# Optimization experiments

Measured on AMD Instinct MI355X. Metric: run time of the kernel, lower is better.

## Reference

```python
"""Hybrid streaming-encoder block (1 layer): adaLN-conditioned sandwich-normed
single mixer sub-layer whose mixing width is split into two parallel head groups,
(A) gated linear attention (GLA, chunked, chunk-causal) and (B) multi-head latent
attention (DeepSeek-V3 MLA, low-rank q / kv with decoupled rotary key,
block-causal chunk mask). Both groups read the same normalised + modulated input
through ONE combined input projection, each branch is SiLU-gated (Mamba style),
and the concatenated head-group outputs go through ONE output projection.

Inputs:  x (BATCH, SEQ, D_MODEL) f32, c (BATCH, D_MODEL) f32,
         positions (BATCH, SEQ) int32 (absolute stream positions, for rotary)
Output:  (BATCH, SEQ, D_MODEL)
"""
import jax, jax.numpy as jnp
from jax import lax
import numpy as np

D_MODEL = 4096
BATCH = 1
SEQ = 8192
DEPTH = 1

CHUNK = 64
Q_BLOCK = 128

D_MIX = D_MODEL
GLA_WIDTH = D_MIX // 2
GLA_HEADS = 16
GLA_DV = GLA_WIDTH // GLA_HEADS
GLA_DK = GLA_DV // 2
GLA_GATE_RANK = 16
GLA_GATE_TAU = 16.0

MLA_WIDTH = D_MIX - GLA_WIDTH
MLA_HEADS = 16
MLA_DV = MLA_WIDTH // MLA_HEADS
MLA_DN = 128
MLA_DR = 64
MLA_Q_RANK = 1536
MLA_KV_RANK = 512
ROPE_THETA = 10000.0

IN_SPLITS = (
    GLA_HEADS * GLA_DK,
    GLA_HEADS * GLA_DK,
    GLA_WIDTH,
    GLA_GATE_RANK,
    GLA_WIDTH,
    MLA_Q_RANK,
    MLA_KV_RANK,
    MLA_DR,
    MLA_WIDTH,
)
IN_WIDTH = sum(IN_SPLITS)

EPS = 1e-6


def rms_norm(t, g):
    tf = t.astype(jnp.float32)
    y = tf * lax.rsqrt(jnp.mean(tf * tf, axis=-1, keepdims=True) + EPS)
    return (y * g.astype(jnp.float32)).astype(t.dtype)


def apply_rope(t, cos, sin):
    tf = t.astype(jnp.float32)
    t1, t2 = jnp.split(tf, 2, axis=-1)
    return jnp.concatenate([t1 * cos - t2 * sin, t2 * cos + t1 * sin], axis=-1).astype(t.dtype)


def gla_chunk_causal(q, k, v, log_a):
    """Chunked gated linear attention, chunk-causal.
    q, k, log_a: (B,S,H,DK); v: (B,S,H,DV). Every frame of chunk n reads the
    gated state at the end of chunk n:
      S_n = diag(prod_{r in n} a_r) S_{n-1} + sum_{s in n} (k_s * prod_{r>s, r in n} a_r)^T v_s
      o_t = q_t S_n.
    """
    B, S, H, DK = q.shape
    DV = v.shape[-1]
    N = S // CHUNK
    f32 = jnp.float32
    qc = q.reshape(B, N, CHUNK, H, DK).astype(f32)
    kc = k.reshape(B, N, CHUNK, H, DK).astype(f32)
    vc = v.reshape(B, N, CHUNK, H, DV).astype(f32)
    la = log_a.reshape(B, N, CHUNK, H, DK).astype(f32)
    lcum = jnp.cumsum(la, axis=2)
    ltot = lcum[:, :, -1]
    k_dec = kc * jnp.exp(ltot[:, :, None] - lcum)
    q_dec = qc * jnp.exp(ltot)[:, :, None]
    scores = jnp.einsum('bnchd,bnshd->bnhcs', qc, k_dec)
    o_intra = jnp.einsum('bnhcs,bnshv->bnchv', scores, vc)
    kv = jnp.einsum('bnshd,bnshv->bnhdv', k_dec, vc)

    def step(state, inp):
        decay, kv_n = inp
        return decay[..., None] * state + kv_n, state

    s0 = jnp.zeros((B, H, DK, DV), f32)
    _, s_before = lax.scan(step, s0, (jnp.exp(ltot).swapaxes(0, 1), kv.swapaxes(0, 1)))
    s_before = s_before.swapaxes(0, 1)
    o_inter = jnp.einsum('bnchd,bnhdv->bnchv', q_dec, s_before)
    return (o_intra + o_inter).reshape(B, S, H, DV).astype(v.dtype)


def mla_chunk_causal(q_nope, q_rope, k_nope, k_rope, v):
    """Softmax attention with decoupled rotary key, block-causal chunk mask,
    swept over query blocks of Q_BLOCK.
    q_nope, k_nope: (B,S,H,DN); q_rope: (B,S,H,DR); k_rope: (B,S,DR); v: (B,S,H,DV)
    """
    B, S, H, DN = q_nope.shape
    DR = q_rope.shape[-1]
    nb = S // Q_BLOCK
    scale = (DN + DR) ** -0.5
    key_chunk = jnp.arange(S) // CHUNK

    def block(args):
        qn, qr, i = args
        s = (jnp.einsum('bqhd,bkhd->bhqk', qn, k_nope)
             + jnp.einsum('bqhr,bkr->bhqk', qr, k_rope)).astype(jnp.float32) * scale
        q_chunk = (i * Q_BLOCK + jnp.arange(Q_BLOCK)) // CHUNK
        mask = key_chunk[None, :] <= q_chunk[:, None]
        s = jnp.where(mask[None, None], s, -jnp.inf)
        p = jax.nn.softmax(s, axis=-1).astype(v.dtype)
        return jnp.einsum('bhqk,bkhv->bqhv', p, v)

    qn_b = q_nope.reshape(B, nb, Q_BLOCK, H, DN).swapaxes(0, 1)
    qr_b = q_rope.reshape(B, nb, Q_BLOCK, H, DR).swapaxes(0, 1)
    out = lax.map(block, (qn_b, qr_b, jnp.arange(nb)))
    return out.swapaxes(0, 1).reshape(B, S, H, v.shape[-1])


def setup_inputs(seed: int = 0) -> dict:
    key = jax.random.key(seed)
    ks = jax.random.split(key, 20)
    f32 = jnp.float32
    nrm = lambda k, shape, s: jax.random.normal(k, shape, f32) * s
    x = nrm(ks[0], (BATCH, SEQ, D_MODEL), 1.0)
    c = nrm(ks[1], (BATCH, D_MODEL), 1.0)
    offset = jax.random.randint(ks[2], (BATCH, 1), 0, 4096, dtype=jnp.int32)
    positions = (offset + jnp.arange(SEQ, dtype=jnp.int32)[None, :]).astype(jnp.int32)
    w_ada = nrm(ks[3], (D_MODEL, 3 * D_MODEL), 0.5 * D_MODEL ** -0.5)
    b_ada = nrm(ks[4], (3 * D_MODEL,), 0.01)
    g_pre = 1.0 + nrm(ks[5], (D_MODEL,), 0.02)
    g_post = 1.0 + nrm(ks[6], (D_MODEL,), 0.02)
    w_in = nrm(ks[7], (D_MODEL, IN_WIDTH), D_MODEL ** -0.5)
    w_alpha_up = nrm(ks[8], (GLA_GATE_RANK, GLA_HEADS * GLA_DK), GLA_GATE_RANK ** -0.5)
    b_alpha = nrm(ks[9], (GLA_HEADS * GLA_DK,), 0.1)
    g_gla_out = 1.0 + nrm(ks[10], (GLA_DV,), 0.02)
    g_q_norm = 1.0 + nrm(ks[11], (MLA_Q_RANK,), 0.02)
    w_uq = nrm(ks[12], (MLA_Q_RANK, MLA_HEADS * (MLA_DN + MLA_DR)), MLA_Q_RANK ** -0.5)
    g_kv_norm = 1.0 + nrm(ks[13], (MLA_KV_RANK,), 0.02)
    w_ukv = nrm(ks[14], (MLA_KV_RANK, MLA_HEADS * (MLA_DN + MLA_DV)), MLA_KV_RANK ** -0.5)
    w_out = nrm(ks[15], (D_MIX, D_MODEL), D_MIX ** -0.5)
    return {"x": x, "c": c, "positions": positions, "w_ada": w_ada, "b_ada": b_ada,
            "g_pre": g_pre, "g_post": g_post, "w_in": w_in, "w_alpha_up": w_alpha_up,
            "b_alpha": b_alpha, "g_gla_out": g_gla_out, "g_q_norm": g_q_norm, "w_uq": w_uq,
            "g_kv_norm": g_kv_norm, "w_ukv": w_ukv, "w_out": w_out}


def reference(x, c, positions, w_ada, b_ada, g_pre, g_post, w_in, w_alpha_up, b_alpha,
              g_gla_out, g_q_norm, w_uq, g_kv_norm, w_ukv, w_out):
    B, S, D = x.shape
    half = MLA_DR // 2
    inv_freq = ROPE_THETA ** (-jnp.arange(half, dtype=jnp.float32) / half)
    ang = positions.astype(jnp.float32)[..., None] * inv_freq
    cos, sin = jnp.cos(ang), jnp.sin(ang)
    offsets = [int(o) for o in np.cumsum(IN_SPLITS)[:-1]]

    for _ in range(DEPTH):
        mod = jax.nn.silu(c) @ w_ada + b_ada
        shift, scale, gate = jnp.split(mod, 3, axis=-1)
        h = rms_norm(x, g_pre) * (1.0 + scale[:, None]) + shift[:, None]

        proj = h @ w_in
        (g_q, g_k, g_v, g_alr, g_gate,
         m_cq, m_ckv, m_kr, m_gate) = jnp.split(proj, offsets, axis=-1)

        q_a = g_q.reshape(B, S, GLA_HEADS, GLA_DK) * (GLA_DK ** -0.5)
        k_a = g_k.reshape(B, S, GLA_HEADS, GLA_DK)
        v_a = g_v.reshape(B, S, GLA_HEADS, GLA_DV)
        log_a = jax.nn.log_sigmoid((g_alr @ w_alpha_up + b_alpha).astype(jnp.float32)) / GLA_GATE_TAU
        log_a = log_a.reshape(B, S, GLA_HEADS, GLA_DK)
        o_a = gla_chunk_causal(q_a, k_a, v_a, log_a)
        o_a = rms_norm(o_a, g_gla_out).reshape(B, S, GLA_WIDTH) * jax.nn.silu(g_gate)

        q_b = (rms_norm(m_cq, g_q_norm) @ w_uq).reshape(B, S, MLA_HEADS, MLA_DN + MLA_DR)
        q_nope, q_rope = q_b[..., :MLA_DN], q_b[..., MLA_DN:]
        q_rope = apply_rope(q_rope, cos[:, :, None, :], sin[:, :, None, :])
        kv_b = (rms_norm(m_ckv, g_kv_norm) @ w_ukv).reshape(B, S, MLA_HEADS, MLA_DN + MLA_DV)
        k_nope, v_b = kv_b[..., :MLA_DN], kv_b[..., MLA_DN:]
        k_rope = apply_rope(m_kr, cos, sin)
        o_b = mla_chunk_causal(q_nope, q_rope, k_nope, k_rope, v_b)
        o_b = o_b.reshape(B, S, MLA_WIDTH) * jax.nn.silu(m_gate)

        mix = jnp.concatenate([o_a, o_b], axis=-1) @ w_out
        x = x + gate[:, None] * rms_norm(mix, g_post)
    return x
```

## Files before the change

kernel.hip:

```cpp
#include <hip/hip_runtime.h>
#include <cstdio>
#include <cstdint>

typedef unsigned short bf16_t;
typedef short bf16x8 __attribute__((ext_vector_type(8)));
typedef float f32x4 __attribute__((ext_vector_type(4)));
typedef float f32x2 __attribute__((ext_vector_type(2)));
typedef unsigned u32x4 __attribute__((ext_vector_type(4)));
typedef unsigned u32x2 __attribute__((ext_vector_type(2)));

constexpr int S = 8192, DM = 4096, NT = 512, NWAVES = 8;
constexpr int IN_WIDTH = 10320, NPROJ = 10240, NTHIN = 80;
constexpr int PC_GQ = 0, PC_GK = 1024, PC_GV = 2048, PC_GGATE = 4096, PC_MCQ = 6144, PC_MCKV = 7680, PC_MGATE = 8192;
constexpr int NQ = 3072, NKV = 4096, QRANK = 1536, KVRANK = 512;
constexpr int NCH = 128, GH = 16;
constexpr float EPS = 1e-6f;
constexpr float C2 = 0.07216878364870322f * 1.4426950408889634f;

constexpr size_t MiB = 1u << 20;
constexpr size_t WS_CTL = 0, CTL_ZERO_BYTES = 256 * 1024, WS_MODP = 1 * MiB, WS_ROPE = 2 * MiB, WS_SSQQ = 4 * MiB, WS_SSQKV = 5 * MiB, WS_SSQMIX = 6 * MiB, WS_DECAY = 8 * MiB, WS_THIN = 9 * MiB,
                 WS_KR = 12 * MiB, WS_WTALL = 16 * MiB, WS_WTUQ = 97 * MiB, WS_WTUKV = 106 * MiB, WS_WTOUT = 110 * MiB, WS_H = 142 * MiB, WS_PROJ = 206 * MiB,
                 WS_Q = 366 * MiB, WS_KV = 414 * MiB, WS_KVN = 478 * MiB, WS_SN = 542 * MiB, WS_MIXIN = 574 * MiB, WS_MIX = 142 * MiB  , WS_END = 638 * MiB;
constexpr int CW_BAR = 4096;

// ... 202 lines not shown
            PG8_LDA(At, 1, 1); PG8_STAGE(PG8_SB(1, 0), b3, voffB); PG8_STAGE(PG8_SB(1, 1), b3 + hstepB, voffB); PG8_STAGE(PG8_SA(1, 0), a3, voffA);
            PG8_WAIT_V(8); PG8_WAIT_L(0); PG8_BAR; PG8_MMA(1, 0, At, B0); PG8_MMA(1, 1, At, B1); PG8_BAR; PG8_SCHED;
            } else {
            PG8_LDB(B0, 0, 0); PG8_SCHED; PG8_LDA(At, 0, 0); PG8_STAGE(PG8_SA(1, 1), a1 + hstepA, voffA);
            PG8_WAIT_L(8); PG8_BAR; PG8_WAIT_L(0); PG8_MMA(0, 0, At, B0); PG8_BAR; PG8_SCHED;
            PG8_LDB(B1, 0, 1); PG8_STAGE(PG8_SB(0, 0), b2, voffB);
            PG8_BAR; PG8_WAIT_L(0); PG8_MMA(0, 1, At, B1); PG8_BAR;
            PG8_LDA(At, 0, 1); PG8_STAGE(PG8_SA(0, 0), a2, voffA);
            PG8_BAR; PG8_WAIT_L(0); PG8_MMA(1, 0, At, B0); PG8_BAR; PG8_SCHED;
            PG8_STAGE(PG8_SB(0, 1), b2 + hstepB, voffB);
            PG8_WAIT_V(6); PG8_BAR; PG8_MMA(1, 1, At, B1); PG8_BAR;
            PG8_LDB(B0, 1, 0); PG8_SCHED; PG8_LDA(At, 1, 0); PG8_STAGE(PG8_SA(0, 1), a2 + hstepA, voffA);
            PG8_WAIT_L(8); PG8_BAR; PG8_WAIT_L(0); PG8_MMA(0, 0, At, B0); PG8_BAR; PG8_SCHED;
            PG8_LDB(B1, 1, 1); PG8_STAGE(PG8_SB(1, 0), b3, voffB);
            PG8_BAR; PG8_WAIT_L(0); PG8_MMA(0, 1, At, B1); PG8_BAR;
            PG8_LDA(At, 1, 1); PG8_STAGE(PG8_SA(1, 0), a3, voffA);
            PG8_BAR; PG8_WAIT_L(0); PG8_MMA(1, 0, At, B0); PG8_BAR; PG8_SCHED;
            PG8_STAGE(PG8_SB(1, 1), b3 + hstepB, voffB);
            PG8_WAIT_V(6); PG8_BAR; PG8_MMA(1, 1, At, B1); PG8_BAR;
            }
        }
        if constexpr (ALIGN_EPI) { if (wr == 0) PG8_BAR; }
        if constexpr (!Epi::AFTER_DRAIN) { E(acc, cur, wr, wc, fr, fq); S.done(cur); }
        if (!has_next) break;
#pragma unroll
        for (int a = 0; a < 2; ++a)
#pragma unroll
            for (int b = 0; b < 2; ++b)
#pragma unroll
                for (int m = 0; m < 4; ++m)
#pragma unroll
                    for (int n = 0; n < 2; ++n) acc[a][b][m][n] = (f32x4){0.f, 0.f, 0.f, 0.f};
        cur = nxt; cA = nA; cB = nB; ++ui;
        if constexpr (ALIGN_EPI) { if (wr == 1) PG8_BAR; }
    }
    PG8_WAIT_V(0);
    if constexpr (!ALIGN_EPI) { if (wr == 0) PG8_BAR; }
    PG8_BAR;
    if constexpr (Epi::AFTER_DRAIN) { E.fused(acc, cur, wr, wc, fr, fq, lds, wid, lane); S.done(cur); }
#undef PG8_SA
#undef PG8_SB
#undef PG8_STAGE
#undef PG8_LDA
#undef PG8_LDB
#undef PG8_MMA
#undef PG8_WAIT_V
#undef PG8_WAIT_L
#undef PG8_BAR
#undef PG8_SCHED
}
}


#define GAS __attribute__((address_space(1)))
#define LAS __attribute__((address_space(3)))
typedef GAS unsigned gu32;
#define RLX_AGENT __ATOMIC_RELAXED, __HIP_MEMORY_SCOPE_AGENT
constexpr int RING_BYTES = 131072;
constexpr int LDSCTL_OFF = RING_BYTES, MISC_OFF = LDSCTL_OFF + 320;
constexpr int LDS_BYTES = 147456;
#ifndef CUT_MASK
#define CUT_MASK 0x00
#endif
constexpr int N_PHASES = 8;

#define XB_TMO      128
#define XB_XCNT(j)  (256  + 64 * (j))
#define XB_XSUB(j)  (1280 + 64 * (j))
#define XB_XGEN(j)  (2304 + 64 * (j))
#define XB_TOP      3328
#define XB_TOPGEN   3392
#define XCD_BAR_WORDS 3456
#define XB_SPIN_CAP (1u << 22)

__device__ __forceinline__ unsigned xb_ld(unsigned* p)              { return __hip_atomic_load(p, __ATOMIC_RELAXED, __HIP_MEMORY_SCOPE_AGENT); }
__device__ __forceinline__ unsigned xb_add(unsigned* p, unsigned v) { return __hip_atomic_fetch_add(p, v, __ATOMIC_RELAXED, __HIP_MEMORY_SCOPE_AGENT); }
__device__ __forceinline__ unsigned xb_xcc_id() { return (unsigned)__builtin_amdgcn_s_getreg((3 << 11) | 20) & 0xFu; }
#define XB_SPIN(cond, bar) do { unsigned _sp = 0; while (cond) { __builtin_amdgcn_s_sleep(1); \
    if ((++_sp & 255u) == 0u) { if (xb_ld(&(bar)[XB_TMO])) break; if (_sp > XB_SPIN_CAP) { atomicAdd(&(bar)[XB_TMO], 1u); break; } } } } while (0)

struct XcdBarrier {
    unsigned* bar; unsigned x;
    volatile LAS unsigned* st;
};

__device__ __forceinline__ XcdBarrier xcd_barrier_post(unsigned* bar, volatile LAS unsigned* st) {
    XcdBarrier b; b.bar = bar; b.x = xb_xcc_id(); b.st = st;
    if (threadIdx.x == 0) (void)xb_add(&bar[XB_XCNT(b.x)], 1u);
    return b;
}
__device__ __forceinline__ void xcd_barrier_complete(unsigned* bar, unsigned x, unsigned& nloc, unsigned& nx) {
    const unsigned G = gridDim.x * gridDim.y * gridDim.z;
    unsigned sum, cnt, mine, sp = 0u;
    for (;;) {
        sum = 0u; cnt = 0u; mine = 0u;
#pragma unroll
        for (unsigned j = 0; j < 16; ++j) { const unsigned c = xb_ld(&bar[XB_XCNT(j)]); sum += c; cnt += (c > 0u) ? 1u : 0u; mine = (j == x) ? c : mine; }
        if (sum == G) break;
        __builtin_amdgcn_s_sleep(1);
        if ((++sp & 255u) == 0u) { if (xb_ld(&bar[XB_TMO])) break; if (sp > XB_SPIN_CAP) { atomicAdd(&bar[XB_TMO], 1u); break; } }
    }
    nloc = mine > 0u ? mine : 1u; nx = cnt > 0u ? cnt : 1u;
}

__device__ __forceinline__ void xcd_barrier(const XcdBarrier& b) {
    asm volatile("s_waitcnt vmcnt(0)" ::: "memory");
    __syncthreads();
    if (threadIdx.x == 0) {
        unsigned* bar = b.bar;
        __builtin_amdgcn_s_waitcnt(0);
        unsigned nloc = b.st[0], nx = b.st[1];
        if (nloc == 0u) { xcd_barrier_complete(bar, b.x, nloc, nx); b.st[0] = nloc; b.st[1] = nx; }
        const unsigned old = xb_add(&bar[XB_XSUB(b.x)], 1u);
        const unsigned gen = old / nloc;
        if (old + 1u == (gen + 1u) * nloc) {
            __builtin_amdgcn_fence(__ATOMIC_RELEASE, "agent");
            asm volatile("s_waitcnt vmcnt(0)" ::: "memory");
            const unsigned og = xb_add(&bar[XB_TOP], 1u);
            const unsigned tg = og / nx;
            if (og + 1u == (tg + 1u) * nx) xb_add(&bar[XB_TOPGEN], 1u);
            else XB_SPIN(xb_ld(&bar[XB_TOPGEN]) == tg, bar);
            __builtin_amdgcn_fence(__ATOMIC_ACQUIRE, "agent");
            xb_add(&bar[XB_XGEN(b.x)], 1u);
            asm volatile("s_waitcnt vmcnt(0)" ::: "memory");
        } else {
            XB_SPIN(xb_ld(&bar[XB_XGEN(b.x)]) == gen, bar);
            __builtin_amdgcn_fence(__ATOMIC_ACQUIRE, "agent");
            asm volatile("s_waitcnt vmcnt(0)" ::: "memory");
        }
    }
    __syncthreads();
}


enum { TM_IN = 0, TM_UQ = 1, TM_UKV = 2, TM_OUT = 3 };
__device__ __forceinline__ int dst_row(int mode, int n) {
    if (mode == TM_IN) {
        if (n < 4096) return n;
        if (n < 4112) return NPROJ + (n - 4096);
        if (n < 6160) return PC_GGATE + (n - 4112);
        if (n < 7696) return PC_MCQ + (n - 6160);
        if (n < 8208) return PC_MCKV + (n - 7696);
        if (n < 8272) { const int p = n - 8208; return NPROJ + 16 + 2 * (p & 31) + (p >> 5); }
        return PC_MGATE + (n - 8272);
    } else if (mode == TM_UQ) {
        const int h = n / 192, d = n % 192;
        if (d < 128) return h * 128 + d;
        const int p = d - 128; return 2048 + h * 64 + 2 * (p & 31) + (p >> 5);
    } else if (mode == TM_UKV) {
        const int h = n / 256, d = n % 256;
        return d < 128 ? h * 128 + d : 2048 + h * 128 + (d - 128);
    } else return n;
}
struct TrMat { const float* W; bf16_t* WT; const float* rowscale; int K, N, mode, nblk; };
__device__ __forceinline__ void tr_load(const TrMat& t, int item, int lane, f32x4 (&v)[16]) {
    const int kb = item / t.nblk, nb = item - kb * t.nblk, k0 = 64 * kb, n0 = 64 * nb, c = lane & 15, rp = lane >> 4;
    const bool ok = n0 + 4 * c < t.N;
    const float* p = t.W + (size_t)(k0 + 2 * rp) * t.N + n0 + 4 * c;
#pragma unroll
    for (int i = 0; i < 8; ++i)
#pragma unroll
        for (int j = 0; j < 2; ++j) v[2 * i + j] = ok ? __builtin_nontemporal_load((const f32x4*)(p + (size_t)(8 * i + j) * t.N)) : (f32x4){0.f, 0.f, 0.f, 0.f};
}
__device__ __forceinline__ unsigned cvtpk_rne(float lo, float hi) { unsigned r; asm volatile("v_cvt_pk_bf16_f32 %0, %1, %2" : "=v"(r) : "v"(lo), "v"(hi)); return r; }
__device__ __forceinline__ void tr_store(const TrMat& t, int item, int lane, const f32x4 (&v)[16], float* scrf) {
    unsigned* scr = (unsigned*)scrf;
    const int kb = item / t.nblk, nb = item - kb * t.nblk, k0 = 64 * kb, n0 = 64 * nb, c = lane & 15, rp = lane >> 4;
    const float cs = (t.mode == TM_IN && n0 < 1024) ? 0.125f : 1.f;
#pragma unroll
    for (int i = 0; i < 8; ++i) { const int kk = 2 * rp + 8 * i; const float s0 = (t.rowscale ? t.rowscale[k0 + kk] : 1.f) * cs, s1 = (t.rowscale ? t.rowscale[k0 + kk + 1] : 1.f) * cs;
        unsigned* d = scr + (rp + 4 * i) * 65 + 4 * c;
        d[0] = cvtpk_rne(v[2 * i][0] * s0, v[2 * i + 1][0] * s1); d[1] = cvtpk_rne(v[2 * i][1] * s0, v[2 * i + 1][1] * s1);
        d[2] = cvtpk_rne(v[2 * i][2] * s0, v[2 * i + 1][2] * s1); d[3] = cvtpk_rne(v[2 * i][3] * s0, v[2 * i + 1][3] * s1); }
    __builtin_amdgcn_s_waitcnt(0xC07F); asm volatile("" ::: "memory");
    const int q = lane & 7, nr = lane >> 3;
#pragma unroll
    for (int j = 0; j < 8; ++j) { const int n = nr + 8 * j; const unsigned* s = scr + (4 * q) * 65 + n;
        if (n0 + n < t.N) { u32x4 o; o.x = s[0]; o.y = s[65]; o.z = s[130]; o.w = s[195];
            *(u32x4*)(t.WT + (size_t)dst_row(t.mode, n0 + n) * t.K + k0 + 8 * q) = o; } }
    __builtin_amdgcn_s_waitcnt(0xC07F); asm volatile("" ::: "memory");
}
__device__ __forceinline__ float mod_at(const float* __restrict__ MODP, const float* __restrict__ b_ada, int j) {
    float v = b_ada[j];
#pragma unroll
    for (int s = 0; s < 16; ++s) v += MODP[(size_t)s * 12288 + j];
    return v;
}
__device__ __forceinline__ f32x2 cos_sin_f32arg(float ang) {
    const double a = (double)ang;
    const double n = __builtin_rint(a * 0.63661977236758134308);
    double r = __builtin_fma(-n, 1.57079632679489655800e+00, a); r = __builtin_fma(-n, 6.12323399573676603587e-17, r);
    const double r2 = r * r;
    const double sn = r + r * r2 * (-1.0 / 6 + r2 * (1.0 / 120 + r2 * (-1.0 / 5040 + r2 * (1.0 / 362880 + r2 * (-1.0 / 39916800)))));
    const double cs = 1.0 + r2 * (-0.5 + r2 * (1.0 / 24 + r2 * (-1.0 / 720 + r2 * (1.0 / 40320 + r2 * (-1.0 / 3628800 + r2 * (1.0 / 479001600))))));
    const int q = ((int)(long long)n) & 3;
    double co, si;
    if (q == 0) { co = cs; si = sn; } else if (q == 1) { co = -sn; si = cs; } else if (q == 2) { co = -cs; si = -sn; } else { co = sn; si = -cs; }
    return (f32x2){(float)co, (float)si};
}
struct P0Args { const float *w_in, *w_uq, *w_ukv, *w_out, *g_qn, *g_kvn, *c, *w_ada; const int* pos; bf16_t *WTALL, *WTUQ, *WTUKV, *WTOUT; float* MODP; f32x2* ROPE; };
__device__ __forceinline__ void p0_prologue(const P0Args& a, float* ldsf, int vcu, int G) {
    const int tid = threadIdx.x, wave = tid >> 6, lane = tid & 63;
    float* scr = ldsf + wave * (64 * 33); float* sc = ldsf + 8 * 64 * 33;
    for (int i = tid; i < DM; i += NT) sc[i] = silu_f(a.c[i]);
    __syncthreads();
    const int gw = vcu * NWAVES + wave, NGW = G * NWAVES;
    if (G == 256) {
        const int s = vcu >> 4, cset = vcu & 15, kb = s * 256 + wave * 32;
        const float* wp = a.w_ada + (size_t)kb * 12288 + cset * 768 + 4 * lane;
        f32x4 acc0 = {0.f, 0.f, 0.f, 0.f}, acc1 = acc0, acc2 = acc0;
#pragma unroll 8
        for (int k = 0; k < 32; ++k) { const float av = sc[kb + k]; const f32x4* rp = (const f32x4*)(wp + (size_t)k * 12288);
            const f32x4 w0 = __builtin_nontemporal_load(rp), w1 = __builtin_nontemporal_load(rp + 64), w2 = __builtin_nontemporal_load(rp + 128);
            acc0 += av * w0; acc1 += av * w1; acc2 += av * w2; }
        float* red = ldsf + wave * 768 + 4 * lane;
        *(f32x4*)red = acc0; *(f32x4*)(red + 256) = acc1; *(f32x4*)(red + 512) = acc2;
        __syncthreads();
        for (int e = tid; e < 768; e += NT) { float t = 0.f;
#pragma unroll
            for (int w = 0; w < 8; ++w) t += ldsf[w * 768 + e];
            a.MODP[(size_t)s * 12288 + cset * 768 + e] = t; }
        __syncthreads();
    } else
    for (int task = gw; task < 96 * 16; task += NGW) {
        const int g = task % 96, s = task / 96, k0 = s * 256;
        const float* wp = a.w_ada + (size_t)k0 * 12288 + g * 128 + 2 * lane;
        f32x2 acc = {0.f, 0.f};
#pragma unroll 16
        for (int k = 0; k < 256; ++k) { const f32x2 w = __builtin_nontemporal_load((const f32x2*)(wp + (size_t)k * 12288)); const float av = sc[k0 + k]; acc.x += av * w.x; acc.y += av * w.y; }
        *(f32x2*)(a.MODP + (size_t)s * 12288 + g * 128 + 2 * lane) = acc;
    }
    constexpr int I_IN = (DM / 64) * ((IN_WIDTH + 63) / 64), I_UQ = (QRANK / 64) * (NQ / 64), I_UKV = (KVRANK / 64) * (NKV / 64), I_OUT = (DM / 64) * (DM / 64), I_ALL = I_IN + I_UQ + I_UKV + I_OUT;
    const TrMat mIN{a.w_in, a.WTALL, nullptr, DM, IN_WIDTH, TM_IN, (IN_WIDTH + 63) / 64}, mUQ{a.w_uq, a.WTUQ, a.g_qn, QRANK, NQ, TM_UQ, NQ / 64},
                mUKV{a.w_ukv, a.WTUKV, a.g_kvn, KVRANK, NKV, TM_UKV, NKV / 64}, mOUT{a.w_out, a.WTOUT, nullptr, DM, DM, TM_OUT, DM / 64};
#define TR_PICK(it_, M_, r_) do { r_ = (it_); if (r_ < I_IN) M_ = mIN; else { r_ -= I_IN; if (r_ < I_UQ) M_ = mUQ; else { r_ -= I_UQ; if (r_ < I_UKV) M_ = mUKV; else { r_ -= I_UKV; M_ = mOUT; } } } } while (0)
    { int it = (G == 256) ? gw : (gw + NGW - (96 * 16) % NGW) % NGW; f32x4 v[16], vn[16]; TrMat M = mIN, Mn = mIN; int r = 0, rn = 0;
      if (it < I_ALL) { TR_PICK(it, M, r); tr_load(M, r, lane, v); }
      while (it < I_ALL) { const int nxt = it + NGW;
          if (nxt < I_ALL) { TR_PICK(nxt, Mn, rn); tr_load(Mn, rn, lane, vn); }
          tr_store(M, r, lane, v, scr);
#pragma unroll
          for (int i = 0; i < 16; ++i) v[i] = vn[i];
          M = Mn; r = rn; it = nxt; } }
#undef TR_PICK
    for (int idx = vcu * NT + tid; idx < S * 32; idx += G * NT) {
        const int s = idx >> 5, i = idx & 31;
        const float inv_freq = powf(10000.0f, -(float)i / 32.0f);
        a.ROPE[idx] = cos_sin_f32arg((float)a.pos[s] * inv_freq);
    }
}
__device__ __forceinline__ void p1_hnorm(const float* __restrict__ x, const float* __restrict__ g_pre, const float* __restrict__ MODP, const float* __restrict__ b_ada, bf16_t* __restrict__ H, float* ldsf, int vcu, int G) {
    float* tA = ldsf; float* tB = ldsf + DM;
    { float sh[8], sc[8];
#pragma unroll
      for (int j = 0; j < 8; ++j) { sh[j] = b_ada[threadIdx.x + NT * j]; sc[j] = b_ada[DM + threadIdx.x + NT * j]; }
#pragma unroll 4
      for (int s = 0; s < 16; ++s) { const float* mp = MODP + (size_t)s * 12288 + threadIdx.x;
#pragma unroll
          for (int j = 0; j < 8; ++j) { sh[j] += mp[NT * j]; sc[j] += mp[DM + NT * j]; } }
#pragma unroll
      for (int j = 0; j < 8; ++j) { const int c = threadIdx.x + NT * j; tA[c] = g_pre[c] * (1.f + sc[j]); tB[c] = sh[j]; } }
    __syncthreads();
    const int wave = threadIdx.x >> 6, lane = threadIdx.x & 63;
    for (int m = vcu * NWAVES + wave; m < S; m += G * NWAVES) {
        const f32x4* xr = (const f32x4*)(x + (size_t)m * DM) + lane;
        f32x4 v[16]; float ss = 0.f;
#pragma unroll
        for (int j = 0; j < 16; ++j) { v[j] = __builtin_nontemporal_load(xr + 64 * j); ss += (v[j].x * v[j].x + v[j].y * v[j].y) + (v[j].z * v[j].z + v[j].w * v[j].w); }
        const float rstd = 1.0f / sqrtf(wave_sum(ss) * (1.f / DM) + EPS);
        u32x2* o = (u32x2*)(H + (size_t)m * DM) + lane;
#pragma unroll
        for (int j = 0; j < 16; ++j) { const int c = 256 * j + 4 * lane;
            const f32x4 av = *(const f32x4*)(tA + c), bv = *(const f32x4*)(tB + c);
            u32x2 w; w.x = pk2(v[j].x * rstd * av.x + bv.x, v[j].y * rstd * av.y + bv.y); w.y = pk2(v[j].z * rstd * av.z + bv.z, v[j].w * rstd * av.w + bv.w);
            o[64 * j] = w; }
    }
    __syncthreads();
}
constexpr int TB_PITCH = 544;
constexpr size_t THINP_STRIDE = (size_t)S * NTHIN;
__device__ __forceinline__ void thin_gemm(const bf16_t* __restrict__ H, const bf16_t* __restrict__ WTHIN, float* __restrict__ THINP, float* ldsf, int vcu, int G) {
    const int tid = threadIdx.x, wave = tid >> 6, lane = tid & 63, fr = lane & 15, fq = lane >> 4;
    char* lb = (char*)ldsf;
    const int srow = tid >> 5, sc16 = tid & 31;
    for (int it = vcu; it < 256; it += G) {
        const int rbk = it >> 2, kq = it & 3;
        const bf16_t* ap = H + (size_t)(rbk * 128 + wave * 16 + fr) * DM + kq * 1024 + 8 * fq;
        const bf16_t* bg = WTHIN + (size_t)srow * DM + kq * 1024 + sc16 * 8;
        f32x4 acc[5];
#pragma unroll
        for (int j = 0; j < 5; ++j) acc[j] = (f32x4){0.f, 0.f, 0.f, 0.f};
        bf16x8 st[5], av[8];
#pragma unroll
        for (int i = 0; i < 5; ++i) st[i] = *(const bf16x8*)(bg + (size_t)(16 * i) * DM);
#pragma unroll
        for (int ks = 0; ks < 8; ++ks) av[ks] = *(const bf16x8*)(ap + ks * 32);
#pragma unroll
        for (int i = 0; i < 5; ++i) *(bf16x8*)(lb + (srow + 16 * i) * TB_PITCH + sc16 * 16) = st[i];
        __syncthreads();
#pragma unroll
        for (int c = 0; c < 4; ++c) {
            const char* cur = lb + (c & 1) * (80 * TB_PITCH) + fr * TB_PITCH + fq * 16;
            bf16x8 an[8];
            if (c + 1 < 4) {
#pragma unroll
                for (int i = 0; i < 5; ++i) st[i] = *(const bf16x8*)(bg + (size_t)(16 * i) * DM + (c + 1) * 256);
#pragma unroll
                for (int ks = 0; ks < 8; ++ks) an[ks] = *(const bf16x8*)(ap + (c + 1) * 256 + ks * 32);
            }
            __builtin_amdgcn_sched_barrier(0);
#pragma unroll
            for (int ks = 0; ks < 8; ++ks)
#pragma unroll
                for (int j = 0; j < 5; ++j) { const bf16x8 bv = *(const bf16x8*)(cur + (16 * j) * TB_PITCH + ks * 64); acc[j] = __builtin_amdgcn_mfma_f32_16x16x32_bf16(bv, av[ks], acc[j], 0, 0, 0); }
            __builtin_amdgcn_sched_barrier(0);
            if (c + 1 < 4) {
#pragma unroll
                for (int i = 0; i < 5; ++i) *(bf16x8*)(lb + ((c + 1) & 1) * (80 * TB_PITCH) + (srow + 16 * i) * TB_PITCH + sc16 * 16) = st[i];
#pragma unroll
                for (int ks = 0; ks < 8; ++ks) av[ks] = an[ks];
            }
            __syncthreads();
        }
        float* op = THINP + (size_t)kq * THINP_STRIDE + (size_t)(rbk * 128 + wave * 16 + fr) * NTHIN + 4 * fq;
#pragma unroll
        for (int j = 0; j < 5; ++j) *(f32x4*)(op + 16 * j) = acc[j];
    }
}
__device__ __forceinline__ void p3_krope(const float* __restrict__ THIN, const f32x2* __restrict__ ROPE, bf16_t* __restrict__ KR, int vcu, int G) {
    for (int idx = vcu * NT + threadIdx.x; idx < S * 32; idx += G * NT) { const int m = idx >> 5, i = idx & 31;
        const float* tp = THIN + (size_t)m * NTHIN + 16 + 2 * i;
        const f32x2 xx = (*(const f32x2*)tp + *(const f32x2*)(tp + THINP_STRIDE)) + (*(const f32x2*)(tp + 2 * THINP_STRIDE) + *(const f32x2*)(tp + 3 * THINP_STRIDE)); const f32x2 cs = ROPE[idx];
        *(unsigned*)(KR + (size_t)m * 64 + 2 * i) = pk2(xx.x * cs.x - xx.y * cs.y, xx.y * cs.x + xx.x * cs.y); }
}
__device__ __forceinline__ void p7_final(const float* __restrict__ x, const bf16_t* __restrict__ MIXB, const float* __restrict__ SSQMIX, const float* __restrict__ g_post, const float* __restrict__ MODP, const float* __restrict__ b_ada, float* __restrict__ out, float* ldsf, int vcu, int G) {
    float* tG = ldsf;
    { float gt[8];
#pragma unroll
      for (int j = 0; j < 8; ++j) gt[j] = b_ada[2 * DM + threadIdx.x + NT * j];
#pragma unroll 8
      for (int s = 0; s < 16; ++s) { const float* mp = MODP + (size_t)s * 12288 + 2 * DM + threadIdx.x;
#pragma unroll
          for (int j = 0; j < 8; ++j) gt[j] += mp[NT * j]; }
#pragma unroll
      for (int j = 0; j < 8; ++j) { const int c = threadIdx.x + NT * j; tG[c] = gt[j] * g_post[c]; } }
    __syncthreads();
    const int wave = threadIdx.x >> 6, lane = threadIdx.x & 63;
    for (int m = vcu * NWAVES + wave; m < S; m += G * NWAVES) {
        const float rstd = 1.0f / sqrtf(wave_sum(SSQMIX[(size_t)m * 64 + lane]) * (1.f / DM) + EPS);
        const u32x2* mr = (const u32x2*)(MIXB + (size_t)m * DM) + lane; const f32x4* xr = (const f32x4*)(x + (size_t)m * DM) + lane;
        f32x4* o = (f32x4*)(out + (size_t)m * DM) + lane;
#pragma unroll
        for (int jj = 0; jj < 16; jj += 8) { f32x4 xv[8]; u32x2 mv[8];
#pragma unroll
            for (int j = 0; j < 8; ++j) { xv[j] = __builtin_nontemporal_load(xr + 64 * (jj + j)); mv[j] = __builtin_nontemporal_load(mr + 64 * (jj + j)); }
#pragma unroll
            for (int j = 0; j < 8; ++j) { const f32x4 g = *(const f32x4*)(tG + 256 * (jj + j) + 4 * lane);
                const f32x4 mf = {__uint_as_float(mv[j].x << 16), __uint_as_float(mv[j].x & 0xffff0000u), __uint_as_float(mv[j].y << 16), __uint_as_float(mv[j].y & 0xffff0000u)};
                __builtin_nontemporal_store(xv[j] + g * (mf * rstd), o + 64 * (jj + j)); } }
    }
}


namespace att {
typedef short s16x4 __attribute__((ext_vector_type(4)));
typedef float f32x16 __attribute__((ext_vector_type(16)));
constexpr int NW = 8, QBLK = 32, KVBLK = 64, QB = NW * QBLK;
constexpr int SHM_V = KVBLK * 128 * 2, SHM_K = KVBLK * 384;
constexpr int LDS_K = 2 * SHM_V, LDS_WS = 2 * SHM_V + 2 * SHM_K, LDS_QR = LDS_WS + NW * 64 * 4, LDS_BYTES = LDS_QR + NW * 4096;
constexpr float THR = 6.f;
#define ATT_KOFF(row, c) ((row) * 384 + ((((c) & ~7) | (((c) & 7) ^ (((row) >> 1) & 7))) << 4))
#define SBAR() __builtin_amdgcn_sched_barrier(0)
__device__ __forceinline__ int v_st(int k, int c) { const int kk = (k & ~0xC) | ((k & 4) << 1) | ((k & 8) >> 1); return ((kk >> 3) * 4 + (c >> 5)) * 512 + ((kk & 7) * 32 + (c & 31)) * 2; }
__device__ __forceinline__ int v_rd_base(int lane) { return ((lane & 3) << 3) | (((lane >> 2) & 3) << 6) | (((lane >> 4) & 1) << 5) | (((lane >> 5) & 1) << 8); }
constexpr int v_rd_off(int d0, int ks, int half) { return d0 * 512 + ks * 4096 + half * 2048; }
__device__ __forceinline__ int crow(int r, int hi) { return (r & 3) + 8 * (r >> 2) + 4 * hi; }
typedef float f32x2_t __attribute__((ext_vector_type(2))); typedef __bf16 bf16x2_t __attribute__((ext_vector_type(2)));
__device__ __forceinline__ unsigned cvtpk(float lo, float hi) { f32x2_t v = {lo, hi}; bf16x2_t b = __builtin_convertvector(v, bf16x2_t); return __builtin_bit_cast(unsigned, b); }

__device__ __forceinline__ void partialSM(f32x16& p0, f32x16& p1, float& m_reg, float& alpha, bool act) {
    float pmax = p0[0];
#pragma unroll
    for (int r = 1; r < 16; ++r) pmax = fmaxf(pmax, p0[r]);
#pragma unroll
    for (int r = 0; r < 16; ++r) pmax = fmaxf(pmax, p1[r]);
    { auto rr = __builtin_amdgcn_permlane32_swap(__float_as_uint(pmax), __float_as_uint(pmax), false, false);
      pmax = fmaxf(__uint_as_float(rr[0]), __uint_as_float(rr[1])); }
    if (!act) pmax = -__builtin_inff();
    float mn;
    if (__builtin_expect(__all((pmax - m_reg) <= THR), 1)) { mn = m_reg; alpha = 1.f; }
    else { mn = fmaxf(m_reg, pmax); alpha = __builtin_amdgcn_exp2f(m_reg - mn); m_reg = mn; }
    if (!act) mn = __builtin_inff();
#pragma unroll
    for (int r = 0; r < 16; ++r) p0[r] = p0[r] - mn;
#pragma unroll
    for (int r = 0; r < 16; ++r) p1[r] = p1[r] - mn;
// ... 475 lines not shown
```

Before: 1.524 ms.

## Transpose weights in block-wide 64x256 tiles with double-buffered LDS

The weight transpose/bf16-cast prologue moves from per-wave 64x64 tiles to block-cooperative 64x256 tiles. Each wave loads 8 rows of 256 contiguous floats, packs them into a double-buffered padded LDS tile, and all waves write transposed rows after a block barrier. The RMS-norm row scales are staged in LDS first instead of being read from global memory per element. The goal is wider coalesced reads and writes and fewer scattered scale loads, at the cost of block-level syncs and more LDS use.

New measurement: 1.498 ms. Within noise of the previous version (-1.7%).

```diff
diff --git a/kernel.hip b/kernel.hip
--- a/kernel.hip
+++ b/kernel.hip
@@ -378,33 +378,31 @@
         return d < 128 ? h * 128 + d : 2048 + h * 128 + (d - 128);
     } else return n;
 }
-struct TrMat { const float* W; bf16_t* WT; const float* rowscale; int K, N, mode, nblk; };
-__device__ __forceinline__ void tr_load(const TrMat& t, int item, int lane, f32x4 (&v)[16]) {
-    const int kb = item / t.nblk, nb = item - kb * t.nblk, k0 = 64 * kb, n0 = 64 * nb, c = lane & 15, rp = lane >> 4;
-    const bool ok = n0 + 4 * c < t.N;
-    const float* p = t.W + (size_t)(k0 + 2 * rp) * t.N + n0 + 4 * c;
-#pragma unroll
-    for (int i = 0; i < 8; ++i)
-#pragma unroll
-        for (int j = 0; j < 2; ++j) v[2 * i + j] = ok ? __builtin_nontemporal_load((const f32x4*)(p + (size_t)(8 * i + j) * t.N)) : (f32x4){0.f, 0.f, 0.f, 0.f};
-}
+struct TrMat { const float* W; bf16_t* WT; int K, N, mode, nblk, rsoff; };
 __device__ __forceinline__ unsigned cvtpk_rne(float lo, float hi) { unsigned r; asm volatile("v_cvt_pk_bf16_f32 %0, %1, %2" : "=v"(r) : "v"(lo), "v"(hi)); return r; }
-__device__ __forceinline__ void tr_store(const TrMat& t, int item, int lane, const f32x4 (&v)[16], float* scrf) {
-    unsigned* scr = (unsigned*)scrf;
-    const int kb = item / t.nblk, nb = item - kb * t.nblk, k0 = 64 * kb, n0 = 64 * nb, c = lane & 15, rp = lane >> 4;
+constexpr int TR_P = 257, TR_T = 32 * TR_P;
+__device__ __forceinline__ void tr_tile_load(const TrMat& t, int tile, int wave, int lane, f32x4 (&v)[8]) {
+    const int kb = tile / t.nblk, nb = tile - kb * t.nblk, k0 = 64 * kb, n0 = 256 * nb;
+    const bool ok = n0 + 4 * lane < t.N;
+    const float* p = t.W + (size_t)(k0 + 8 * wave) * t.N + n0 + 4 * lane;
+#pragma unroll
+    for (int i = 0; i < 8; ++i) v[i] = ok ? __builtin_nontemporal_load((const f32x4*)(p + (size_t)i * t.N)) : (f32x4){0.f, 0.f, 0.f, 0.f};
+}
+__device__ __forceinline__ void tr_tile_pack(const TrMat& t, int tile, int wave, int lane, const f32x4 (&v)[8], unsigned* T, const float* rsl) {
+    const int kb = tile / t.nblk, nb = tile - kb * t.nblk, k0 = 64 * kb, n0 = 256 * nb;
     const float cs = (t.mode == TM_IN && n0 < 1024) ? 0.125f : 1.f;
-#pragma unroll
-    for (int i = 0; i < 8; ++i) { const int kk = 2 * rp + 8 * i; const float s0 = (t.rowscale ? t.rowscale[k0 + kk] : 1.f) * cs, s1 = (t.rowscale ? t.rowscale[k0 + kk + 1] : 1.f) * cs;
-        unsigned* d = scr + (rp + 4 * i) * 65 + 4 * c;
-        d[0] = cvtpk_rne(v[2 * i][0] * s0, v[2 * i + 1][0] * s1); d[1] = cvtpk_rne(v[2 * i][1] * s0, v[2 * i + 1][1] * s1);
-        d[2] = cvtpk_rne(v[2 * i][2] * s0, v[2 * i + 1][2] * s1); d[3] = cvtpk_rne(v[2 * i][3] * s0, v[2 * i + 1][3] * s1); }
-    __builtin_amdgcn_s_waitcnt(0xC07F); asm volatile("" ::: "memory");
-    const int q = lane & 7, nr = lane >> 3;
-#pragma unroll
-    for (int j = 0; j < 8; ++j) { const int n = nr + 8 * j; const unsigned* s = scr + (4 * q) * 65 + n;
-        if (n0 + n < t.N) { u32x4 o; o.x = s[0]; o.y = s[65]; o.z = s[130]; o.w = s[195];
+    unsigned* d = T + (4 * wave) * TR_P + 4 * lane;
+#pragma unroll
+    for (int pr = 0; pr < 4; ++pr) { const float s0 = (t.rsoff >= 0 ? rsl[t.rsoff + k0 + 8 * wave + 2 * pr] : 1.f) * cs, s1 = (t.rsoff >= 0 ? rsl[t.rsoff + k0 + 8 * wave + 2 * pr + 1] : 1.f) * cs;
+#pragma unroll
+        for (int c = 0; c < 4; ++c) d[pr * TR_P + c] = cvtpk_rne(v[2 * pr][c] * s0, v[2 * pr + 1][c] * s1); }
+}
+__device__ __forceinline__ void tr_tile_store(const TrMat& t, int tile, int wave, int lane, const unsigned* T) {
+    const int kb = tile / t.nblk, nb = tile - kb * t.nblk, k0 = 64 * kb, n0 = 256 * nb, q = lane & 7;
+#pragma unroll
+    for (int j = 0; j < 4; ++j) { const int n = 32 * wave + 8 * j + (lane >> 3); const unsigned* s = T + (4 * q) * TR_P + n;
+        if (n0 + n < t.N) { u32x4 o; o.x = s[0]; o.y = s[TR_P]; o.z = s[2 * TR_P]; o.w = s[3 * TR_P];
             *(u32x4*)(t.WT + (size_t)dst_row(t.mode, n0 + n) * t.K + k0 + 8 * q) = o; } }
-    __builtin_amdgcn_s_waitcnt(0xC07F); asm volatile("" ::: "memory");
 }
 __device__ __forceinline__ float mod_at(const float* __restrict__ MODP, const float* __restrict__ b_ada, int j) {
     float v = b_ada[j];
@@ -456,18 +454,24 @@
         for (int k = 0; k < 256; ++k) { const f32x2 w = __builtin_nontemporal_load((const f32x2*)(wp + (size_t)k * 12288)); const float av = sc[k0 + k]; acc.x += av * w.x; acc.y += av * w.y; }
         *(f32x2*)(a.MODP + (size_t)s * 12288 + g * 128 + 2 * lane) = acc;
     }
-    constexpr int I_IN = (DM / 64) * ((IN_WIDTH + 63) / 64), I_UQ = (QRANK / 64) * (NQ / 64), I_UKV = (KVRANK / 64) * (NKV / 64), I_OUT = (DM / 64) * (DM / 64), I_ALL = I_IN + I_UQ + I_UKV + I_OUT;
-    const TrMat mIN{a.w_in, a.WTALL, nullptr, DM, IN_WIDTH, TM_IN, (IN_WIDTH + 63) / 64}, mUQ{a.w_uq, a.WTUQ, a.g_qn, QRANK, NQ, TM_UQ, NQ / 64},
-                mUKV{a.w_ukv, a.WTUKV, a.g_kvn, KVRANK, NKV, TM_UKV, NKV / 64}, mOUT{a.w_out, a.WTOUT, nullptr, DM, DM, TM_OUT, DM / 64};
-#define TR_PICK(it_, M_, r_) do { r_ = (it_); if (r_ < I_IN) M_ = mIN; else { r_ -= I_IN; if (r_ < I_UQ) M_ = mUQ; else { r_ -= I_UQ; if (r_ < I_UKV) M_ = mUKV; else { r_ -= I_UKV; M_ = mOUT; } } } } while (0)
-    { int it = (G == 256) ? gw : (gw + NGW - (96 * 16) % NGW) % NGW; f32x4 v[16], vn[16]; TrMat M = mIN, Mn = mIN; int r = 0, rn = 0;
-      if (it < I_ALL) { TR_PICK(it, M, r); tr_load(M, r, lane, v); }
-      while (it < I_ALL) { const int nxt = it + NGW;
-          if (nxt < I_ALL) { TR_PICK(nxt, Mn, rn); tr_load(Mn, rn, lane, vn); }
-          tr_store(M, r, lane, v, scr);
-#pragma unroll
-          for (int i = 0; i < 16; ++i) v[i] = vn[i];
-          M = Mn; r = rn; it = nxt; } }
+    constexpr int T_IN = (DM / 64) * ((IN_WIDTH + 255) / 256), T_UQ = (QRANK / 64) * (NQ / 256), T_UKV = (KVRANK / 64) * (NKV / 256), T_OUT = (DM / 64) * (DM / 256), T_ALL = T_IN + T_UQ + T_UKV + T_OUT;
+    const TrMat mIN{a.w_in, a.WTALL, DM, IN_WIDTH, TM_IN, (IN_WIDTH + 255) / 256, -1}, mUQ{a.w_uq, a.WTUQ, QRANK, NQ, TM_UQ, NQ / 256, 0},
+                mUKV{a.w_ukv, a.WTUKV, KVRANK, NKV, TM_UKV, NKV / 256, QRANK}, mOUT{a.w_out, a.WTOUT, DM, DM, TM_OUT, DM / 256, -1};
+#define TR_PICK(it_, M_, r_) do { r_ = (it_); if (r_ < T_IN) M_ = mIN; else { r_ -= T_IN; if (r_ < T_UQ) M_ = mUQ; else { r_ -= T_UQ; if (r_ < T_UKV) M_ = mUKV; else { r_ -= T_UKV; M_ = mOUT; } } } } while (0)
+    __syncthreads();
+    for (int i = tid; i < QRANK + KVRANK; i += NT) sc[i] = i < QRANK ? a.g_qn[i] : a.g_kvn[i - QRANK];
+    __syncthreads();
+    { unsigned* T = (unsigned*)ldsf; f32x4 v[8]; TrMat M = mIN; int r = 0, buf = 0;
+      int t = vcu;
+      if (t < T_ALL) { TR_PICK(t, M, r); tr_tile_load(M, r, wave, lane, v); }
+      for (; t < T_ALL; t += G, buf ^= 1) {
+          tr_tile_pack(M, r, wave, lane, v, T + buf * TR_T, sc);
+          const TrMat Mc = M; const int rc = r;
+          if (t + G < T_ALL) { TR_PICK(t + G, M, r); tr_tile_load(M, r, wave, lane, v); }
+          __syncthreads();
+          tr_tile_store(Mc, rc, wave, lane, T + buf * TR_T);
+      }
+      __syncthreads(); }
 #undef TR_PICK
     for (int idx = vcu * NT + tid; idx < S * 32; idx += G * NT) {
         const int s = idx >> 5, i = idx & 31;
```
